# Kernel optimization log

Hardware: AMD Instinct MI355X
Metric: run time of the kernel (lower is better)

## Reference

```python
import jax, jax.numpy as jnp
from jax import lax

D_MODEL = 1024
BATCH = 2
SEQ = 8192
DEPTH = 2
DEC_BATCH = 32
DEC_SEQ = 4
PAST_LEN = 8192
PAGE_SIZE = 128

N_A_LAYERS = DEPTH // 2
N_B_LAYERS = DEPTH - N_A_LAYERS
GDN_HEADS = 8
GDN_DK = 128
GDN_DV = 128
GDN_QK_DIM = GDN_HEADS * GDN_DK
GDN_V_DIM = GDN_HEADS * GDN_DV
GDN_CONV_DIM = 2 * GDN_QK_DIM + GDN_V_DIM
GDN_PROJ = GDN_CONV_DIM + GDN_V_DIM + 2 * GDN_HEADS
CONV_W = 4
GDN_CHUNK = 64
NSA_HEADS = 16
NSA_KV_HEADS = 4
NSA_HPG = NSA_HEADS // NSA_KV_HEADS
NSA_DH = D_MODEL // NSA_HEADS
CMP_BLOCK = 32
CMP_STRIDE = 16
CMP_HIDDEN = NSA_DH
SEL_BLOCK = 64
N_SEL = 16
WINDOW = 512
Q_BLOCK = 128
NSA_QG = NSA_HEADS * NSA_DH + 3 * NSA_HEADS
NSA_KV_PROJ = 6 * NSA_KV_HEADS * NSA_DH
PEER_HEADS = 8
PEER_DQ = 256
PEER_HALF = PEER_DQ // 2
N_KEYS = 128
N_EXPERTS = N_KEYS * N_KEYS
PEER_TOPK = 16
PEER_TOKEN_BLOCK = 128
EPS = 1e-6
NEG = -1e30
BIG = 1e30


def rmsnorm(x, gain):
    xf = x.astype(jnp.float32)
    y = xf * lax.rsqrt(jnp.mean(xf * xf, axis=-1, keepdims=True) + EPS)
    return (y * gain.astype(jnp.float32)).astype(x.dtype)


def l2norm(x):
    xf = x.astype(jnp.float32)
    return xf * lax.rsqrt(jnp.sum(xf * xf, axis=-1, keepdims=True) + EPS)


def masked_softmax(s, mask):
    s = jnp.where(mask, s, NEG)
    m = jnp.max(s, axis=-1, keepdims=True)
    p = jnp.exp(s - m) * mask
    return p / jnp.maximum(jnp.sum(p, axis=-1, keepdims=True), 1e-30)


def alibi_slopes():
    h = jnp.arange(1, NSA_HEADS + 1, dtype=jnp.float32)
    return jnp.exp2(-8.0 * h / NSA_HEADS).reshape(NSA_KV_HEADS, NSA_HPG)


def short_conv(u, buf0, w):
    L = u.shape[1]
    buf = jnp.concatenate([buf0.astype(u.dtype), u], axis=1)
    y = sum(buf[:, i:i + L] * w[i] for i in range(CONV_W))
    return jax.nn.silu(y), buf[:, L:]


def gated_delta_rule(q, k, v, g, beta, s0):
    Bsz, L, H, DK = q.shape
    C = GDN_CHUNK if L % GDN_CHUNK == 0 else L
    n = L // C

    def chunks(t):
        t = t.reshape((Bsz, n, C, H) + t.shape[3:])
        return jnp.moveaxis(t, (1, 3), (0, 2))

    qc, kc, vc, gc, bc = chunks(q), chunks(k), chunks(v), chunks(g), chunks(beta)
    gcum = jnp.cumsum(gc, axis=-1)
    idx = jnp.arange(C)
    lower = idx[:, None] >= idx[None, :]
    strict = idx[:, None] > idx[None, :]
    diff = gcum[..., :, None] - gcum[..., None, :]
    decay = jnp.where(lower, jnp.exp(jnp.where(lower, diff, 0.0)), 0.0)
    kb = kc * bc[..., None]
    a_mat = jnp.where(strict, jnp.einsum('nbhik,nbhjk->nbhij', kb, kc) * decay, 0.0)
    eye = jnp.eye(C, dtype=jnp.float32)
    t_mat = lax.linalg.triangular_solve(eye + a_mat, jnp.broadcast_to(eye, a_mat.shape),
                                        left_side=True, lower=True, unit_diagonal=True)
    u = t_mat @ (vc * bc[..., None])
    w = t_mat @ (kb * jnp.exp(gcum)[..., None])
    qk = jnp.where(lower, jnp.einsum('nbhik,nbhjk->nbhij', qc, kc) * decay, 0.0)

    def step(S, xs):
        q_i, k_i, u_i, w_i, g_i, qk_i = xs
        v_new = u_i - w_i @ S
        o = (q_i * jnp.exp(g_i)[..., None]) @ S + qk_i @ v_new
        g_last = g_i[..., -1]
        k_dec = k_i * jnp.exp(g_last[..., None] - g_i)[..., None]
        S = S * jnp.exp(g_last)[..., None, None] + jnp.einsum('bhck,bhcv->bhkv', k_dec, v_new)
        return S, o

    S, o = lax.scan(step, s0, (qc, kc, u, w, gcum, qk))
    o = jnp.moveaxis(o, (0, 2), (1, 3)).reshape(Bsz, L, H, v.shape[-1])
    return o, S


def gdn_mixer(h, s0, conv0, w_in, conv_w, a_log, dt_bias, o_gain, w_out):
    B, L, _ = h.shape
    proj = h @ w_in
    qkv, conv_state = short_conv(proj[..., :GDN_CONV_DIM], conv0, conv_w)
    z = proj[..., GDN_CONV_DIM:GDN_CONV_DIM + GDN_V_DIM].reshape(B, L, GDN_HEADS, GDN_DV)
    a = proj[..., GDN_CONV_DIM + GDN_V_DIM:GDN_CONV_DIM + GDN_V_DIM + GDN_HEADS].astype(jnp.float32)
    b = proj[..., GDN_CONV_DIM + GDN_V_DIM + GDN_HEADS:].astype(jnp.float32)
    q = l2norm(qkv[..., :GDN_QK_DIM].reshape(B, L, GDN_HEADS, GDN_DK)) * (GDN_DK ** -0.5)
    k = l2norm(qkv[..., GDN_QK_DIM:2 * GDN_QK_DIM].reshape(B, L, GDN_HEADS, GDN_DK))
    v = qkv[..., 2 * GDN_QK_DIM:].reshape(B, L, GDN_HEADS, GDN_DV).astype(jnp.float32)
    g = -jnp.exp(a_log.astype(jnp.float32)) * jax.nn.softplus(a + dt_bias.astype(jnp.float32))
    beta = jax.nn.sigmoid(b)
    o, s_new = gated_delta_rule(q, k, v, g, beta, s0.astype(jnp.float32))
    o = rmsnorm(o, o_gain) * jax.nn.silu(z.astype(jnp.float32))
    return o.reshape(B, L, GDN_V_DIM).astype(h.dtype) @ w_out, s_new, conv_state


def peer(h, w_q, sub_keys, u, v):
    shape = h.shape
    flat = h.reshape(-1, D_MODEL)
    n = flat.shape[0]
    blk = PEER_TOKEN_BLOCK
    nb = -(-n // blk)
    flat = jnp.pad(flat, ((0, nb * blk - n), (0, 0))).reshape(nb, blk, D_MODEL)

    def block(hb):
        q = (hb @ w_q).reshape(blk, PEER_HEADS, 2, PEER_HALF)
        s = jnp.einsum('thpd,hpkd->thpk', q, sub_keys, preferred_element_type=jnp.float32)
        s1, i1 = lax.top_k(s[:, :, 0], PEER_TOPK)
        s2, i2 = lax.top_k(s[:, :, 1], PEER_TOPK)
        cand = (s1[..., :, None] + s2[..., None, :]).reshape(blk, PEER_HEADS, PEER_TOPK * PEER_TOPK)
        cidx = (i1[..., :, None] * N_KEYS + i2[..., None, :]).reshape(blk, PEER_HEADS, PEER_TOPK * PEER_TOPK)
        top_s, pos = lax.top_k(cand, PEER_TOPK)
        eidx = jnp.take_along_axis(cidx, pos, axis=-1)
        gate = jax.nn.softmax(top_s, axis=-1)
        ue = u[eidx]
        ve = v[eidx]
        act = jax.nn.gelu(jnp.einsum('td,thkd->thk', hb, ue, preferred_element_type=jnp.float32))
        return jnp.einsum('thk,thkd->td', (gate * act).astype(ve.dtype), ve,
                          preferred_element_type=jnp.float32)

    out = lax.map(block, flat).reshape(nb * blk, D_MODEL)[:n]
    return out.reshape(shape).astype(h.dtype)


def shared_kv_rows(x, kv_ln, kv_w, k_gain):
    B, L, _ = x.shape
    kv = (rmsnorm(x, kv_ln) @ kv_w).reshape(B, L, 6, NSA_KV_HEADS, NSA_DH)
    k_sel = rmsnorm(kv[:, :, 2], k_gain[1])
    k_win = rmsnorm(kv[:, :, 4], k_gain[2])
    rows = jnp.stack([kv[:, :, 0], kv[:, :, 1], k_sel, kv[:, :, 3]], axis=2)
    win = jnp.stack([k_win, kv[:, :, 5]], axis=2)
    return rows, win


def compress(seq, w1, pe, w2):
    B, T, G, Dh = seq.shape
    n_chunk = T // CMP_STRIDE
    c = seq[:, :n_chunk * CMP_STRIDE].reshape(B, n_chunk, CMP_STRIDE, G, Dh)
    first = jnp.einsum('bcrgd,rdh->bcgh', c, w1[:CMP_STRIDE])
    second = jnp.einsum('bcrgd,rdh->bcgh', c, w1[CMP_STRIDE:])
    pe_term = jnp.einsum('rd,rdh->h', pe, w1)
    hid = jax.nn.gelu(first[:, :-1] + second[:, 1:] + pe_term)
    return jnp.einsum('bcgh,hd->bcgd', hid, w2)


def nsa_context(rows, win_all, win_pos0, q_block, band_len, k_gain, phi_w1, phi_pe, phi_w2):
    B, T = rows.shape[:2]
    k_cmp = rmsnorm(compress(rows[:, :, 0], phi_w1[0], phi_pe[0], phi_w2[0]), k_gain[0])
    v_cmp = compress(rows[:, :, 1], phi_w1[1], phi_pe[1], phi_w2[1])
    n_cmp = k_cmp.shape[1]
    cmp_start = jnp.arange(n_cmp, dtype=jnp.int32) * CMP_STRIDE
    cmp_end = cmp_start + CMP_BLOCK - 1
    n_sel = -(-T // SEL_BLOCK)
    sel = jnp.pad(rows[:, :, 2:], ((0, 0), (0, n_sel * SEL_BLOCK - T), (0, 0), (0, 0), (0, 0)))
    sel = sel.reshape(B, n_sel, SEL_BLOCK, 2, NSA_KV_HEADS, NSA_DH).transpose(3, 0, 4, 1, 2, 5)
    sel_start = jnp.arange(n_sel, dtype=jnp.int32) * SEL_BLOCK
    overlap = ((cmp_start[:, None] < sel_start[None, :] + SEL_BLOCK)
               & (cmp_end[:, None] >= sel_start[None, :])).astype(jnp.float32)
    return (k_cmp, v_cmp, cmp_end, sel[0], sel[1], overlap,
            win_all[:, :, 0], win_all[:, :, 1], win_pos0, q_block, band_len)


def nsa_mixer(h, pos0, ctx, w_qg, q_gain, w_out):
    k_cmp, v_cmp, cmp_end, k_sel, v_sel, overlap, k_win, v_win, win_pos0, q_block, band_len = ctx
    B, L, _ = h.shape
    G, HPG, DH = NSA_KV_HEADS, NSA_HPG, NSA_DH
    nb = L // q_block
    proj = h @ w_qg
    q = rmsnorm(proj[..., :NSA_HEADS * DH].reshape(B, L, G, HPG, DH), q_gain)
    gates = jax.nn.sigmoid(proj[..., NSA_HEADS * DH:].astype(jnp.float32)).reshape(B, L, 3, G, HPG)
    q_b = q.reshape(B, nb, q_block, G, HPG, DH).swapaxes(0, 1)
    g_b = gates.reshape(B, nb, q_block, 3, G, HPG).swapaxes(0, 1)
    t_b = (pos0 + jnp.arange(L, dtype=jnp.int32)).reshape(nb, q_block)
    starts = jnp.arange(nb, dtype=jnp.int32) * q_block
    slopes = alibi_slopes()[None, None, :, :, None]
    n_sel = k_sel.shape[2]
    k_top = min(N_SEL, n_sel)
    blk_ids = jnp.arange(n_sel, dtype=jnp.int32)
    bi = jnp.arange(B)[:, None, None, None]
    gi = jnp.arange(G)[None, None, :, None]
    scale = NSA_DH ** -0.5

    def block(args):
        qq, gg, tt, st = args
        dist_c = (tt[:, None] - cmp_end[None, :]).astype(jnp.float32)
        s_c = jnp.einsum('bqgnd,bcgd->bqgnc', qq, k_cmp, preferred_element_type=jnp.float32) * scale
        s_c = s_c - slopes * dist_c[None, :, None, None, :]
        p_c = masked_softmax(s_c, (dist_c >= 0)[None, :, None, None, :])
        o_c = jnp.einsum('bqgnc,bcgd->bqgnd', p_c.astype(v_cmp.dtype), v_cmp,
                         preferred_element_type=jnp.float32)
        imp = jnp.einsum('bqgnc,cj->bqgj', p_c, overlap)
        cur = tt // SEL_BLOCK
        forced = ((blk_ids[None] == 0) | (blk_ids[None] == cur[:, None])
# ... rest of the reference not shown
```

## Files before the change

### kernel.hip

```cpp
#include <hip/hip_runtime.h>
#include <cstdio>
#include <cstdint>

constexpr int DM = 1024, PB = 2, PT = 8192, SB = 32, SL = 4, PAST = 8192, PAGE = 128;
constexpr int MP = PB * PT;
constexpr int MS = SB * SL;
constexpr int MTOK = MP + MS;
constexpr int GH = 8, GDK = 128, GDV = 128, GCONV = 3072, GPROJ = 4112, CHUNK = 64, NCH = PT / CHUNK;
constexpr int NH = 16, NG = 4, HPG = 4, DH = 64, NQG = 1072, NKV = 1536, NKVQ = 2816, NKVQ_REAL = 2608;
constexpr int WINDOW = 512, NSELP = 128, NSELS = 129, NCMP = 511;
constexpr int PEH = 8, PEDQ = 256, PEHALF = 128, NKEYS = 128, NEXP = 16384, PETOP = 16;
constexpr int NPAGES = PAST / PAGE;
constexpr float EPS = 1e-6f;

constexpr size_t O_YP = 0;
constexpr size_t O_YS = O_YP + (size_t)MP * DM;
constexpr size_t O_KVP = O_YS + (size_t)MS * DM;
constexpr size_t O_WINP = O_KVP + (size_t)MP * 1024;
constexpr size_t O_GDNP = O_WINP + (size_t)PB * 512 * 512;
constexpr size_t O_CONVP = O_GDNP + (size_t)PB * GH * 128 * 128;
constexpr size_t O_KVS = O_CONVP + (size_t)PB * 3 * GCONV;
constexpr size_t O_WINS = O_KVS + (size_t)MS * 1024;
constexpr size_t O_GDNS = O_WINS + (size_t)SB * 512 * 512;
constexpr size_t O_CONVS = O_GDNS + (size_t)SB * GH * 128 * 128;
// ... 83 lines not shown
#define DPP_HMIR 0x141
#define DPP_MIR 0x140
#define DPP_ROR4 0x124
#define DPP_ROR8 0x128
#if USE_PERMSWAP
#define PSWAP16(a, b) asm volatile("s_nop 1\n\tv_permlane16_swap_b32 %0, %1" : "+v"(a), "+v"(b))
#define PSWAP32(a, b) asm volatile("s_nop 1\n\tv_permlane32_swap_b32 %0, %1" : "+v"(a), "+v"(b))
__device__ __forceinline__ float x16_sum(float x) { unsigned a = __builtin_bit_cast(unsigned, x), b = a; PSWAP16(a, b); return __builtin_bit_cast(float, a) + __builtin_bit_cast(float, b); }
__device__ __forceinline__ float x32_sum(float x) { unsigned a = __builtin_bit_cast(unsigned, x), b = a; PSWAP32(a, b); return __builtin_bit_cast(float, a) + __builtin_bit_cast(float, b); }
__device__ __forceinline__ float x16_max(float x) { unsigned a = __builtin_bit_cast(unsigned, x), b = a; PSWAP16(a, b); return fmaxf(__builtin_bit_cast(float, a), __builtin_bit_cast(float, b)); }
__device__ __forceinline__ float x32_max(float x) { unsigned a = __builtin_bit_cast(unsigned, x), b = a; PSWAP32(a, b); return fmaxf(__builtin_bit_cast(float, a), __builtin_bit_cast(float, b)); }
__device__ __forceinline__ unsigned x16_umax(unsigned u) { unsigned a = u, b = u; PSWAP16(a, b); return a > b ? a : b; }
__device__ __forceinline__ unsigned x32_umax(unsigned u) { unsigned a = u, b = u; PSWAP32(a, b); return a > b ? a : b; }
#else
__device__ __forceinline__ float x16_sum(float x) { return x + __shfl_xor(x, 16); }
__device__ __forceinline__ float x32_sum(float x) { return x + __shfl_xor(x, 32); }
__device__ __forceinline__ float x16_max(float x) { return fmaxf(x, __shfl_xor(x, 16)); }
__device__ __forceinline__ float x32_max(float x) { return fmaxf(x, __shfl_xor(x, 32)); }
__device__ __forceinline__ unsigned x16_umax(unsigned u) { const unsigned o = __shfl_xor(u, 16); return u > o ? u : o; }
__device__ __forceinline__ unsigned x32_umax(unsigned u) { const unsigned o = __shfl_xor(u, 32); return u > o ? u : o; }
#endif
__device__ __forceinline__ float row_sum16(float x) { x += dpp_f<DPP_XOR1>(x); x += dpp_f<DPP_XOR2>(x); x += dpp_f<DPP_HMIR>(x); x += dpp_f<DPP_MIR>(x); return x; }
__device__ __forceinline__ float wave_sum(float v) { return x32_sum(x16_sum(row_sum16(v))); }
__device__ __forceinline__ float silu_f(float x) { return x / (1.f + __expf(-x)); }
__device__ __forceinline__ float sigmoid_f(float x) { return 1.f / (1.f + __expf(-x)); }
__device__ __forceinline__ float gelu_tanh(float x) {
    const float u = 0.7978845608028654f * (x + 0.044715f * x * x * x);
    const float e = __expf(2.f * u);
    const float th = 1.f - 2.f / (e + 1.f);
    return 0.5f * x * (1.f + th);
}
__device__ __forceinline__ bf16x8 ld8(const bf16* p) { return *(const bf16x8*)p; }
__device__ __forceinline__ bf16x8 ld8l(const LAS bf16* p) { return *(const LAS bf16x8*)p; }
#define MFMA16(a, b, c) __builtin_amdgcn_mfma_f32_16x16x32_bf16((a), (b), (c), 0, 0, 0)
__device__ __forceinline__ bf16x8 cvt8(f32x4 a, f32x4 b) {
    v4u r; r.x = pk2(a.x, a.y); r.y = pk2(a.z, a.w); r.z = pk2(b.x, b.y); r.w = pk2(b.z, b.w); return __builtin_bit_cast(bf16x8, r);
}

struct Frame {
    LAS unsigned char* lds;
    int tid, lane, wave, G, bid;
    const __attribute__((address_space(4))) char* ka;
    float* out;
    unsigned char* ws;
};
#define WSP(T, off) ((T*)(F.ws + (off)))
__device__ __forceinline__ const float* fin_(const __attribute__((address_space(4))) char* ka, int i) {
    const __attribute__((address_space(4))) char* p = ka; asm volatile("" : "+s"(p));
    return *(const float* const __attribute__((address_space(4)))*)(p + 8 * i);
}
#define FIN(i) fin_(F.ka, (i))
namespace pg8 {
// ... 238 lines not shown
    }
};
struct FnResid {
    float* XS; const float* baseP; const float* baseS;
    __device__ __forceinline__ const float* brow(int row) const { return row < MP ? baseP + (size_t)row * DM : baseS + (size_t)(row - MP) * DM; }
    __device__ __forceinline__ void e8(int row, int col, f32x4 a, f32x4 b) const {
        const float* br = brow(row) + col; float* o = XS + (size_t)row * DM + col;
        const f32x4 x0 = *(const f32x4*)br, x1 = *(const f32x4*)(br + 4);
        *(f32x4*)o = x0 + a; *(f32x4*)(o + 4) = x1 + b;
    }
    __device__ __forceinline__ void e4(int row, int col, f32x4 a) const {
        const float* br = brow(row) + col; float* o = XS + (size_t)row * DM + col;
        *(f32x4*)o = *(const f32x4*)br + a;
    }
};
struct FnF32 {
    float* O; int ld;
    __device__ __forceinline__ void e8(int row, int col, f32x4 a, f32x4 b) const { float* o = O + (size_t)row * ld + col; *(f32x4*)o = a; *(f32x4*)(o + 4) = b; }
    __device__ __forceinline__ void e4(int row, int col, f32x4 a) const { *(f32x4*)(O + (size_t)row * ld + col) = a; }
};
struct FnKvq {
    float* O; const float* ssq;
    __device__ __forceinline__ float rstd(int row) const { const f32x4 s0 = *(const f32x4*)(ssq + (size_t)row * 8), s1 = *(const f32x4*)(ssq + (size_t)row * 8 + 4);
        return 1.f / sqrtf((((s0.x + s0.y) + (s0.z + s0.w)) + ((s1.x + s1.y) + (s1.z + s1.w))) * (1.f / DM) + EPS); }
    __device__ __forceinline__ void e8(int row, int col, f32x4 a, f32x4 b) const {
        if (col < NKVQ_REAL) { const float rs = rstd(row); float* o = O + (size_t)row * NKVQ + col; *(f32x4*)o = a * rs; *(f32x4*)(o + 4) = b * rs; }
    }
    __device__ __forceinline__ void e4(int row, int col, f32x4 a) const {
        if (col < NKVQ_REAL) *(f32x4*)(O + (size_t)row * NKVQ + col) = a * rstd(row);
    }
};

template <class Fn>
__device__ __forceinline__ void skinny_gemm(Frame& F, const bf16* A, const bf16* Bt, int N, int row_base, const Fn& fn) {
    const int fr = F.lane & 15, fq = F.lane >> 4;
    const int nun = N / 16;
    for (int u = F.bid; u < nun; u += F.G) {
        const bf16* ap = Bt + (size_t)(u * 16 + fr) * DM + fq * 8;
        const bf16* bp = A + (size_t)(F.wave * 16 + fr) * DM + fq * 8;
        f32x4 acc = {0.f, 0.f, 0.f, 0.f};
#pragma unroll 8
        for (int ks = 0; ks < 32; ++ks) acc = MFMA16(ld8(ap + ks * 32), ld8(bp + ks * 32), acc);
        fn.e4(row_base + F.wave * 16 + fr, u * 16 + 4 * fq, acc);
    }
}

template <class Fn>
// ... 3 lines not shown
    pg8::gemm_phase<pg8::EpiFn<Fn>, pg8::StaticOrder, true, true>(F.lds, g, S, E);
    skinny_gemm(F, A + (size_t)MP * DM, Bt, N, MP, fn);
}

__device__ __forceinline__ void p0_transpose_item(const float* W, int N, bf16* WT, int row_off, const float* gain, LAS float* scr, int item, int lane) {
    const int nblk = (N + 31) / 32, kb = item / nblk, nb = item % nblk, k0 = 64 * kb, n0 = 32 * nb;
#pragma unroll 8
    for (int i = 0; i < 32; ++i) { const int kk = 2 * i + (lane >> 5); const int n = n0 + (lane & 31);
        float v = 0.f; if (n < N) { v = W[(size_t)(k0 + kk) * N + n]; if (gain) v *= gain[k0 + kk]; }
        scr[kk * 33 + (lane & 31)] = v; }
    LDS_WAIT(); asm volatile("" ::: "memory");
    const int c = lane & 7;
#pragma unroll
    for (int j = 0; j < 4; ++j) { const int n = (lane >> 3) + 8 * j; const LAS float* s = scr + (8 * c) * 33 + n;
        v4u o; o.x = pk2(s[0 * 33], s[1 * 33]); o.y = pk2(s[2 * 33], s[3 * 33]); o.z = pk2(s[4 * 33], s[5 * 33]); o.w = pk2(s[6 * 33], s[7 * 33]);
        if (n0 + n < N) *(v4u*)(WT + (size_t)(row_off + n0 + n) * DM + k0 + 8 * c) = o; }
    LDS_WAIT(); asm volatile("" ::: "memory");
}
__device__ __forceinline__ void rms_row_to_bf16(const float* xrow, bf16* orow, int lane) {
    const f32x4* xr = (const f32x4*)xrow + lane;
    f32x4 v[4]; float s = 0.f;
#pragma unroll
    for (int j = 0; j < 4; ++j) { v[j] = xr[64 * j]; s += (v[j].x * v[j].x + v[j].y * v[j].y) + (v[j].z * v[j].z + v[j].w * v[j].w); }
    const float rstd = 1.f / sqrtf(wave_sum(s) * (1.f / DM) + EPS);
    v2u* o8 = (v2u*)orow + lane;
#pragma unroll
    for (int j = 0; j < 4; ++j) { v2u w; w.x = pk2(v[j].x * rstd, v[j].y * rstd); w.y = pk2(v[j].z * rstd, v[j].w * rstd); o8[64 * j] = w; }
}
__device__ __forceinline__ const float* xin_row(Frame& F, int row) { return row < MP ? FIN(0) + (size_t)row * DM : FIN(1) + (size_t)(row - MP) * DM; }

__device__ __forceinline__ void peer_tables_to_fp8(Frame& F, size_t thr, size_t nthr, size_t lo = 0, size_t hi = (size_t)2 * NEXP * DM / 8) {
    const size_t gt = thr, NGT = nthr;
        for (int t = 0; t < 2; ++t) { const f32x4* src = (const f32x4*)FIN(27 + t); v2u* dst = (v2u*)WSP(unsigned char, t == 0 ? WS_PU : WS_PV); const float* pln = FIN(24);
            for (size_t i0 = lo + gt; i0 < hi; i0 += (size_t)4 * NGT) {
                f32x4 a[4], b[4];
#pragma unroll
                for (int u = 0; u < 4; ++u) { const size_t i = i0 + (size_t)u * NGT; if (i < hi) { a[u] = src[2 * i]; b[u] = src[2 * i + 1]; } }
#pragma unroll
                for (int u = 0; u < 4; ++u) { const size_t i = i0 + (size_t)u * NGT; if (i < hi) {
                    if (t == 0) { const float* gp = pln + ((i >> 21) << 10) + ((i & 127) << 3); a[u] = a[u] * *(const f32x4*)gp * 32.f; b[u] = b[u] * *(const f32x4*)(gp + 4) * 32.f; }
                    else { a[u] = a[u] * 16.f; b[u] = b[u] * 16.f; }
                    int w0 = __builtin_amdgcn_cvt_pk_fp8_f32(a[u].x, a[u].y, 0, false); w0 = __builtin_amdgcn_cvt_pk_fp8_f32(a[u].z, a[u].w, w0, true);
                    int w1 = __builtin_amdgcn_cvt_pk_fp8_f32(b[u].x, b[u].y, 0, false); w1 = __builtin_amdgcn_cvt_pk_fp8_f32(b[u].z, b[u].w, w1, true);
                    dst[((((i >> 21) * 8 + ((i & 127) >> 4)) * (size_t)NEXP + ((i >> 7) & (NEXP - 1))) << 4) + (i & 15)] = (v2u){(unsigned)w0, (unsigned)w1}; } } } }
}

constexpr int FD_BUF = 16384;
__device__ __forceinline__ void fs_direct_task(Frame& F, int task) {
    int lane_ = F.lane; asm volatile("" : "+v"(lane_));
    const int lane = lane_, w = F.wave, fr = lane & 15, fq = lane >> 4, kv = w >> 2, g = w & 3, bs = task >> 4, c0 = (task & 15) * 32;
    LAS unsigned char* L = F.lds; asm volatile("" : "+v"(L));
    const float* cache = FIN(2); const int* pt = (const int*)FIN(6) + bs * NPAGES;
    const float* base[2];
#pragma unroll
    for (int nt = 0; nt < 2; ++nt) { const int t0 = 16 * (c0 + 16 * nt + fr); base[nt] = cache + ((size_t)pt[t0 >> 7] * PAGE + (t0 & 127)) * 1024 + kv * 256 + g * 64 + 8 * fq; }
    const bf16* wsrc[2]; int wdst[2];
#pragma unroll
    for (int q = 0; q < 2; ++q) { const int item = F.tid + 512 * q, kvw = item >> 9, n = (item >> 2) & 127, kq = item & 3;
        wsrc[q] = WSP(bf16, WS_W1BD) + (size_t)(kvw * 128 + n) * 2048 + kvw * 1024 + 8 * kq; wdst[q] = ((kvw * 8 + (n >> 4)) * 64 + kq * 16 + (n & 15)) * 16; }
    f32x4 acc[2][8];
#pragma unroll
    for (int nt = 0; nt < 2; ++nt)
#pragma unroll
        for (int mt = 0; mt < 8; ++mt) acc[nt][mt] = (f32x4){0.f, 0.f, 0.f, 0.f};
    f32x4 S0[2][2], S1[2][2]; v4u wr[2];
#define FD_DATA(S, ks) do { const int ks_ = (ks) < 32 ? (ks) : 31; _Pragma("unroll") for (int nt_ = 0; nt_ < 2; ++nt_) { const float* p_ = base[nt_] + (ks_ >> 1) * 1024 + (ks_ & 1) * 32; S[nt_][0] = *(const f32x4*)p_; S[nt_][1] = *(const f32x4*)(p_ + 4); } } while (0)
#define FD_WLOAD(ks) do { const int ks_ = (ks) < 32 ? (ks) : 31; wr[0] = *(const v4u*)(wsrc[0] + 32 * ks_); wr[1] = *(const v4u*)(wsrc[1] + 32 * ks_); } while (0)
#define FD_WSTORE(buf) do { *(LAS v4u*)(L + (buf) * FD_BUF + wdst[0]) = wr[0]; *(LAS v4u*)(L + (buf) * FD_BUF + wdst[1]) = wr[1]; } while (0)
#define FD_STEP(S, ks, buf) do { bf16x8 b_[2]; _Pragma("unroll") for (int nt_ = 0; nt_ < 2; ++nt_) b_[nt_] = cvt8(S[nt_][0], S[nt_][1]); \
        FD_DATA(S, (ks) + 2); \
        _Pragma("unroll") for (int mt_ = 0; mt_ < 8; ++mt_) { const bf16x8 a_ = *(const LAS bf16x8*)(L + (buf) * FD_BUF + ((kv * 8 + mt_) * 64 + lane) * 16); \
            acc[0][mt_] = MFMA16(a_, b_[0], acc[0][mt_]); acc[1][mt_] = MFMA16(a_, b_[1], acc[1][mt_]); } \
        FD_WSTORE((buf) ^ 1); FD_WLOAD((ks) + 2); \
        __syncthreads(); } while (0)
    FD_WLOAD(0); FD_WSTORE(0); FD_WLOAD(1); FD_DATA(S0, 0); FD_DATA(S1, 1);
    __syncthreads();
#pragma unroll 1
    for (int ks = 0; ks < 32; ks += 2) { FD_STEP(S0, ks, 0); FD_STEP(S1, ks + 1, 1); }
#undef FD_DATA
#undef FD_WLOAD
#undef FD_WSTORE
#undef FD_STEP
    float* fs = WSP(float, WS_FS) + ((size_t)(bs * 4 + g) * 512 + c0 + fr) * 256 + kv * 128 + 4 * fq;
#pragma unroll
    for (int nt = 0; nt < 2; ++nt)
#pragma unroll
        for (int mt = 0; mt < 8; ++mt) *(f32x4*)(fs + (size_t)nt * 16 * 256 + 16 * mt) = acc[nt][mt];
    __syncthreads();
}

__device__ __forceinline__ void p0_prologue(Frame& F) {
    LAS float* scr = (LAS float*)(F.lds + F.wave * 16384);
    const int gw = F.bid * 8 + F.wave, NGW = F.G * 8;
    const int gt = F.bid * 512 + F.tid, NGT = F.G * 512;
    {
        constexpr int I_IN = 128 * 16, I_OA = 32 * 16, I_KV = 48 * 16, I_QG = 34 * 16, I_OB = 32 * 16, I_PQ = 64 * 16;
        constexpr int NITEMS = I_IN + I_OA + I_KV + I_QG + I_OB + 2 * I_PQ;
        for (int it = gw; it < NITEMS; it += NGW) {
            int r = it;
            if (r < I_IN) {
                const int kb = r / 128, nb = r % 128, k0 = 64 * kb, n0 = 32 * nb; const float* W = FIN(8); const float* gain = FIN(7);
#pragma unroll 8
                for (int i = 0; i < 32; ++i) { const int kk = 2 * i + (F.lane >> 5); scr[kk * 33 + (F.lane & 31)] = W[(size_t)(k0 + kk) * GPROJ + n0 + (F.lane & 31)] * gain[k0 + kk]; }
                LDS_WAIT(); asm volatile("" ::: "memory");
                const int c = F.lane & 7;
// ... 28 lines not shown
    {
        bf16* wbd = WSP(bf16, WS_W1BD);
        for (int i = gt; i < 256 * 2048; i += NGT) { const int n = i >> 11, col = i & 2047, kv = n >> 7, sec = (n >> 6) & 1, hh = n & 63;
            float v = 0.f; if ((col >> 10) == kv) { const int k = col & 1023, r = (k >> 6) + 16 * sec, d = k & 63; v = FIN(17)[(((size_t)kv * 32 + r) * 64 + d) * 64 + hh]; }
            wbd[i] = (bf16)f2bf(v); }
    }
    {
        const f32x4* src = (const f32x4*)FIN(3); f32x4* dst = (f32x4*)(F.out + O_WINS);
        const int per_b = 508 * 512 / 4;
        for (int i = gt; i < SB * per_b; i += NGT) { const int b = i / per_b, r = i % per_b; dst[(size_t)b * (512 * 512 / 4) + r] = src[(size_t)b * (512 * 512 / 4) + 4 * 512 / 4 + r]; }
    }
    for (int i = gt; i < SB * NG * 544 * 64; i += NGT) {
        const int d = i & 63, r = (i >> 6) % 544, bg = (i >> 6) / 544, g = bg & 3, b = bg >> 2;
        if (r < 512) { const float* cw = FIN(3) + (((size_t)b * 512 + r) * 2) * 256 + g * 64 + d;
            WSP(bf16, WS_SKWIN)[i] = (bf16)f2bf(cw[0]);
            WSP(bf16, WS_SVWINT)[((size_t)bg * 64 + d) * 544 + r] = (bf16)f2bf(cw[256]); }
        else if (r >= 516) { WSP(bf16, WS_SKWIN)[i] = 0; WSP(bf16, WS_SVWINT)[((size_t)bg * 64 + d) * 544 + r] = 0; }
    }
}

constexpr int P2_QS = 0, P2_KS = 17408, P2_KBGT = 34816, P2_VBT = 53248, P2_AM = 71680, P2_TB = 89088, P2_G = 98304, P2_TF = 99328, P2_XF = 116736;
constexpr int QS_LD = 136, KT_LD = 72, AM_LD = 68, TB_LD = 72;

__device__ __forceinline__ float softplus_f(float x) { return fmaxf(x, 0.f) + log1pf(expf(-fabsf(x))); }

__device__ __forceinline__ void p2_chunk(Frame& F, int unit) {
    const int c = unit & 127, h = (unit >> 7) & 7, b = unit >> 10;
    const int t0 = c * CHUNK, lane = F.lane, w = F.wave, fr = lane & 15, fq = lane >> 4;
    LAS unsigned char* L = F.lds; asm volatile("" : "+v"(L));
    LAS bf16* qs = (LAS bf16*)(L + P2_QS); LAS bf16* ks = (LAS bf16*)(L + P2_KS);
    LAS bf16* kbgT = (LAS bf16*)(L + P2_KBGT); LAS bf16* vbT = (LAS bf16*)(L + P2_VBT);
    LAS float* Am = (LAS float*)(L + P2_AM); LAS bf16* Tb = (LAS bf16*)(L + P2_TB);
    LAS float* Gs = (LAS float*)(L + P2_G);
    const bf16* PROJ = WSP(bf16, WS_PROJ); const bf16* XNA = WSP(bf16, WS_XNA); const float* WAB = WSP(float, WS_WAB);
    const size_t rowb = (size_t)b * PT;
    float beta_r[8];
    {
        f32x4 wa[4], wb[4];
        const float* pa = WAB + (size_t)h * DM + 8 * lane; const float* pb = WAB + (size_t)(8 + h) * DM + 8 * lane;
        wa[0] = *(const f32x4*)pa; wa[1] = *(const f32x4*)(pa + 4); wa[2] = *(const f32x4*)(pa + 512); wa[3] = *(const f32x4*)(pa + 516);
        wb[0] = *(const f32x4*)pb; wb[1] = *(const f32x4*)(pb + 4); wb[2] = *(const f32x4*)(pb + 512); wb[3] = *(const f32x4*)(pb + 516);
        const float Aneg = -expf(FIN(10)[h]), dtb = FIN(11)[h];
#pragma unroll
        for (int tk = 0; tk < 8; ++tk) {
            const int tok = 8 * w + tk; const bf16* xr = XNA + (rowb + t0 + tok) * DM + 8 * lane;
            const v4u x0 = *(const v4u*)xr, x1 = *(const v4u*)(xr + 512);
            float sa = 0.f, sb = 0.f;
#define ACC2(xw, wv0, wv1, i0) { const float lo = bflo(xw), hi = bfhi(xw); sa += lo * wv0[i0] + hi * wv0[i0 + 1]; sb += lo * wv1[i0] + hi * wv1[i0 + 1]; }
            ACC2(x0.x, wa[0], wb[0], 0) ACC2(x0.y, wa[0], wb[0], 2) ACC2(x0.z, wa[1], wb[1], 0) ACC2(x0.w, wa[1], wb[1], 2)
            ACC2(x1.x, wa[2], wb[2], 0) ACC2(x1.y, wa[2], wb[2], 2) ACC2(x1.z, wa[3], wb[3], 0) ACC2(x1.w, wa[3], wb[3], 2)
#undef ACC2
            sa = wave_sum(sa); sb = wave_sum(sb);
            const float g = Aneg * softplus_f(sa + dtb), be = 1.f / (1.f + expf(-sb));
            beta_r[tk] = be;
            if (lane == 0) { Gs[tok] = g; Gs[64 + tok] = be; }
        }
    }
#pragma unroll
    for (int p = 0; p < 3; ++p) {
        const int col0 = p * 1024 + h * 128 + 2 * lane;
        float cw0[4], cw1[4];
#pragma unroll
        for (int i = 0; i < 4; ++i) { const f32x2 cv = *(const f32x2*)(FIN(9) + (size_t)i * GCONV + col0); cw0[i] = cv.x; cw1[i] = cv.y; }
        unsigned xw[11];
#pragma unroll
        for (int rr = 0; rr < 11; ++rr) { const int t = t0 + 8 * w - 3 + rr; xw[rr] = (t >= 0) ? *(const unsigned*)(PROJ + (rowb + t) * 4096 + col0) : 0u; }
        if (c == 127 && w == 7) {
#pragma unroll
            for (int r = 0; r < 3; ++r) { float* o = F.out + O_CONVP + ((size_t)b * 3 + r) * GCONV + col0; o[0] = bflo(xw[8 + r]); o[1] = bfhi(xw[8 + r]); }
        }
#pragma unroll
        for (int tk = 0; tk < 8; ++tk) {
            const int tok = 8 * w + tk;
            float y0 = 0.f, y1 = 0.f;
#pragma unroll
            for (int i = 0; i < 4; ++i) { y0 += cw0[i] * bflo(xw[tk + i]); y1 += cw1[i] * bfhi(xw[tk + i]); }
            y0 = silu_f(y0); y1 = silu_f(y1);
            if (p < 2) {
                const float ss = wave_sum(y0 * y0 + y1 * y1);
                const float rs = (1.f / sqrtf(ss + EPS)) * (p == 0 ? 0.08838834764831845f : 1.f);
                *(LAS unsigned*)((p == 0 ? qs : ks) + tok * QS_LD + 2 * lane) = pk2(y0 * rs, y1 * rs);
            } else {
                vbT[(2 * lane) * KT_LD + tok] = (bf16)f2bf(y0 * beta_r[tk]); vbT[(2 * lane + 1) * KT_LD + tok] = (bf16)f2bf(y1 * beta_r[tk]);
            }
        }
    }
    __syncthreads();
    if (w == 0) { float g = Gs[lane];
#pragma unroll
        for (int o = 1; o < 64; o <<= 1) { const float up = __shfl_up(g, o); if (lane >= o) g += up; }
        Gs[128 + lane] = g; }
    __syncthreads();
    const float glast = Gs[128 + 63];
    const size_t chunk = (size_t)unit;
    if (w < 4) {
        const int mt = w;
        bf16x8 a[4];
#pragma unroll
        for (int kk = 0; kk < 4; ++kk) a[kk] = ld8l(ks + (16 * mt + fr) * QS_LD + 32 * kk + 8 * fq);
#pragma unroll
        for (int nt = 0; nt < 4; ++nt) {
            f32x4 acc = {0.f, 0.f, 0.f, 0.f};
            if (nt <= mt) {
// ... 132 lines not shown
#pragma unroll
        for (int r = 0; r < 3; ++r) buf[r] = FIN(5)[((size_t)bs * 3 + r) * GCONV + col];
#pragma unroll
        for (int i = 0; i < 4; ++i) buf[3 + i] = bf2f(PROJ[(row0 + i) * 4096 + col]);
#pragma unroll
        for (int r = 0; r < 3; ++r) F.out[O_CONVS + ((size_t)bs * 3 + r) * GCONV + col] = buf[4 + r];
        float cw[4];
#pragma unroll
        for (int i = 0; i < 4; ++i) cw[i] = FIN(9)[(size_t)i * GCONV + col];
#pragma unroll
        for (int i = 0; i < 4; ++i) { float y = 0.f;
#pragma unroll
            for (int k = 0; k < 4; ++k) y += cw[k] * buf[i + k];
            Y[(part * 4 + i) * 128 + cc] = silu_f(y); }
    }
    {
        const int i = w >> 1, which = w & 1; const bf16* xr = XNA + (row0 + i) * DM; const float* wr = WAB + (size_t)(which * 8 + h) * DM; float s = 0.f;
        for (int k = lane; k < DM; k += 64) s += bf2f(xr[k]) * wr[k];
        s = wave_sum(s); if (lane == 0) AB[which * 4 + i] = s;
    }
    __syncthreads();
    {
        const int part = w >> 2, i = w & 3; LAS float* y = Y + (part * 4 + i) * 128; const float a = y[lane], bq = y[64 + lane];
        const float ss = wave_sum(a * a + bq * bq); const float rs = (1.f / sqrtf(ss + EPS)) * (part == 0 ? 0.08838834764831845f : 1.f);
        y[lane] = a * rs; y[64 + lane] = bq * rs;
    }
    if (tid == 0) { const float Aneg = -expf(FIN(10)[h]), dtb = FIN(11)[h]; float gc = 0.f;
        for (int i = 0; i < 4; ++i) { const float g = Aneg * softplus_f(AB[i] + dtb); gc += g; AB[8 + i] = g; AB[12 + i] = 1.f / (1.f + expf(-AB[4 + i])); AB[16 + i] = gc; } }
    __syncthreads();
    {
#pragma unroll
        for (int pp = 0; pp < 4; ++pp) { const int pr = 4 * w + pp, which = pr >> 4, i = (pr >> 2) & 3, j = pr & 3;
            const LAS float* x = Y + ((which == 0 ? 1 : 0) * 4 + i) * 128; const LAS float* y = Y + (1 * 4 + j) * 128;
            float s = x[lane] * y[lane] + x[64 + lane] * y[64 + lane]; s = wave_sum(s); if (lane == 0) DOT[pr] = s; }
    }
    __syncthreads();
    float g_[4], be[4], gc[4];
#pragma unroll
    for (int i = 0; i < 4; ++i) { g_[i] = AB[8 + i]; be[i] = AB[12 + i]; gc[i] = AB[16 + i]; }
    float Tm[4][4];
    {
        float A[4][4];
#pragma unroll
        for (int i = 0; i < 4; ++i)
#pragma unroll
            for (int j = 0; j < 4; ++j) A[i][j] = (i > j) ? be[i] * DOT[i * 4 + j] * expf(gc[i] - gc[j]) : 0.f;
#pragma unroll
// ... 89 lines not shown
    for (int c = 0; c + 3 <= NCH; c += 3) {
        P3_STEP(R0, c);     P3_FETCH(R0, (c + 3 < NCH ? c + 3 : NCH - 1));
        P3_STEP(R1, c + 1); P3_FETCH(R1, (c + 4 < NCH ? c + 4 : NCH - 1));
        P3_STEP(R2, c + 2); P3_FETCH(R2, (c + 5 < NCH ? c + 5 : NCH - 1));
    }
    P3_STEP(R0, NCH - 2); P3_STEP(R1, NCH - 1);
#undef P3_FETCH
#undef P3_STEP
    float* So = F.out + O_GDNP + ((size_t)bh * 128) * 128;
#pragma unroll
    for (int n = 0; n < 2; ++n)
#pragma unroll
        for (int r = 0; r < 4; ++r) So[(size_t)(16 * w + 4 * fq + r) * 128 + 32 * s + 16 * n + fr] = Sacc[n][r];
}

__device__ __forceinline__ void p4_row(Frame& F, int row) {
    const int lane = F.lane;
    const float* o = WSP(float, WS_OGDN) + (size_t)row * DM + 16 * lane;
    const bf16* z = WSP(bf16, WS_PROJ) + (size_t)row * 4096 + 3072 + 16 * lane;
    f32x4 v[4]; float ss = 0.f;
#pragma unroll
    for (int j = 0; j < 4; ++j) { v[j] = *(const f32x4*)(o + 4 * j); ss += (v[j].x * v[j].x + v[j].y * v[j].y) + (v[j].z * v[j].z + v[j].w * v[j].w); }
    ss += dpp_f<DPP_XOR1>(ss); ss += dpp_f<DPP_XOR2>(ss); ss += dpp_f<DPP_HMIR>(ss);
    const float rstd = 1.f / sqrtf(ss * (1.f / 128.f) + EPS);
    const v4u z0 = *(const v4u*)z, z1 = *(const v4u*)(z + 8);
    const float* gn = FIN(12) + (16 * lane & 127);
    float zz[16] = {bflo(z0.x), bfhi(z0.x), bflo(z0.y), bfhi(z0.y), bflo(z0.z), bfhi(z0.z), bflo(z0.w), bfhi(z0.w),
                    bflo(z1.x), bfhi(z1.x), bflo(z1.y), bfhi(z1.y), bflo(z1.z), bfhi(z1.z), bflo(z1.w), bfhi(z1.w)};
    unsigned ow[8];
#pragma unroll
    for (int j = 0; j < 8; ++j) { const float a = v[j >> 1][(2 * j) & 3] * rstd * gn[2 * j] * silu_f(zz[2 * j]), bq = v[j >> 1][(2 * j + 1) & 3] * rstd * gn[2 * j + 1] * silu_f(zz[2 * j + 1]); ow[j] = pk2(a, bq); }
    v4u* dst = (v4u*)(WSP(bf16, WS_OG) + (size_t)row * DM + 16 * lane);
    dst[0] = (v4u){ow[0], ow[1], ow[2], ow[3]}; dst[1] = (v4u){ow[4], ow[5], ow[6], ow[7]};
}

typedef __bf16 bf16x2_t __attribute__((ext_vector_type(2)));
__device__ __forceinline__ float dot2_bf16(unsigned w, unsigned x, float acc) { return __builtin_amdgcn_fdot2_f32_bf16(__builtin_bit_cast(bf16x2_t, w), __builtin_bit_cast(bf16x2_t, x), acc, false); }
__device__ __forceinline__ float u2f(unsigned u) { return __builtin_bit_cast(float, u); }
__device__ __forceinline__ unsigned f2u(float f) { return __builtin_bit_cast(unsigned, f); }

constexpr int P8_MAXU = 4;
constexpr int P8_WAVE = P8_MAXU * 2048 + 1024;
constexpr int P8_TOP = 0;
constexpr int P8_TAB = 8 * P8_WAVE;
__device__ __forceinline__ void p8_init_tab(Frame& F) {
    LAS unsigned char* tab = F.lds + P8_TAB;
    if (F.tid < 64) { const int k = F.tid; int i = 0, j = 0;
// ... 234 lines not shown
#pragma unroll
        for (int i = 0; i < 2; ++i) sv[i] = swapsum32(r[2 * i], r[2 * i + 1]);
        const float y0 = x0 + sv[0], y1 = x1 + sv[1];
        if (mode == 0) {
            float* xs = xsb + (size_t)t * DM; xs[0] = y0; xs[8] = y1;
            bf16* xn = WSP(bf16, WS_XNA) + (size_t)t * DM + eoff; xn[0] = (bf16)f2bf(y0); xn[8] = (bf16)f2bf(y1);
            const float ss = wave_sum(y0 * y0 + y1 * y1);
            if (lane == 0) WSP(float, WS_SSQ)[(size_t)t * 8 + slice] = ss;
        } else {
            float* y = (t < MP ? F.out + O_YP + (size_t)t * DM : F.out + O_YS + (size_t)(t - MP) * DM) + eoff;
            y[0] = y0; y[8] = y1;
        }
        if (!more) break;
        t = tn; ia = nia; ib = nib; g0 = ng0; g1 = ng1; x0 = nx0; x1 = nx1;
#pragma unroll
        for (int x = 0; x < 8; ++x) pw[x] = npw[x];
    }
#undef P9V_META
}
#undef P9_GATHER

constexpr float QSCALE = 0.125f * 1.4426950408889634f;
constexpr int PP_VT = 0;
__device__ __forceinline__ float rms64(float v) { return 1.f / sqrtf(wave_sum(v * v) * (1.f / 64.f) + EPS); }

__device__ __forceinline__ void pp_q_row(Frame& F, int row, const float* kvq, const float qg) {
    const int lane = F.lane;
    bf16* qn = WSP(bf16, WS_QN) + (size_t)row * 1024;
#pragma unroll 4
    for (int hd = 0; hd < 16; ++hd) { const float v = kvq[NKV + hd * 64 + lane]; qn[hd * 64 + lane] = (bf16)f2bf(v * rms64(v) * qg); }
    if (lane < 48) WSP(float, WS_GATES)[(size_t)row * 48 + lane] = sigmoid_f(kvq[NKV + 1024 + lane]);
}
__device__ __forceinline__ f32x4 rms64x4(f32x4 v) { const float ss = row_sum16((v.x * v.x + v.y * v.y) + (v.z * v.z + v.w * v.w)); return v * (1.f / sqrtf(ss * (1.f / 64.f) + EPS)); }
__device__ __forceinline__ v2u pk4(f32x4 v) { return (v2u){pk2(v.x, v.y), pk2(v.z, v.w)}; }
__device__ __forceinline__ void pp_prompt_tile(Frame& F, int unit) {
    const int lane = F.lane, w = F.wave, b = unit >> 7, t0 = (unit & 127) * 64, g = lane >> 4, d4 = (lane & 15) * 4;
    LAS unsigned char* L = F.lds; asm volatile("" : "+v"(L));
    LAS bf16* vt = (LAS bf16*)(L + PP_VT);
    const f32x4 kg1 = *(const f32x4*)(FIN(16) + 64 + d4), kg2 = *(const f32x4*)(FIN(16) + 128 + d4), qg = *(const f32x4*)(FIN(22) + d4) * QSCALE;
#pragma unroll 1
    for (int rr = 0; rr < 8; ++rr) {
        const int tl = 8 * w + rr, t = t0 + tl, row = b * PT + t;
        const f32x4* kvq = (const f32x4*)(WSP(float, WS_KVQ) + (size_t)row * NKVQ) + lane;
        f32x4 v[6], q[4], gl = {0.f, 0.f, 0.f, 0.f};
#pragma unroll
        for (int sidx = 0; sidx < 6; ++sidx) v[sidx] = kvq[64 * sidx];
#pragma unroll
        for (int i = 0; i < 4; ++i) q[i] = kvq[64 * (6 + i)];
        if (lane < 12) gl = kvq[640];
        const f32x4 ks = rms64x4(v[2]) * kg1, kw = rms64x4(v[4]) * kg2;
        f32x4* okv = (f32x4*)(F.out + O_KVP + (size_t)row * 1024) + lane;
        okv[0] = v[0]; okv[64] = v[1]; okv[128] = ks; okv[192] = v[3];
        if (t >= PT - WINDOW) { f32x4* owin = (f32x4*)(F.out + O_WINP + ((size_t)b * 512 + (t - (PT - WINDOW))) * 512) + lane; owin[0] = kw; owin[64] = v[5]; }
        const size_t kidx = (((size_t)b * NG + g) * PT + t) * 64 + d4;
        *(v2u*)(WSP(bf16, WS_KSEL) + kidx) = pk4(ks); *(v2u*)(WSP(bf16, WS_KWIN) + kidx) = pk4(kw);
#pragma unroll
// ... 38 lines not shown
__device__ __forceinline__ void compress_finish(Frame& F, const f32x4 (&acc)[4], int kv, int blk, bf16* KC, bf16* VCT) {
    const int lane = F.lane, fr = lane & 15, fq = lane >> 4;
    const float* pet = WSP(float, WS_PETERM) + kv * 64;
    bf16x8 hb[2];
#pragma unroll
    for (int s = 0; s < 2; ++s) { f32x4 h0, h1;
#pragma unroll
        for (int r = 0; r < 4; ++r) { h0[r] = gelu_tanh(acc[2 * s][r] + pet[16 * (2 * s) + 4 * fq + r]); h1[r] = gelu_tanh(acc[2 * s + 1][r] + pet[16 * (2 * s + 1) + 4 * fq + r]); }
        hb[s] = cvt8(h0, h1); }
    const float* w2 = FIN(19) + (size_t)kv * 64 * 64;
    f32x4 o[4];
#pragma unroll
    for (int dt = 0; dt < 4; ++dt) { o[dt] = (f32x4){0.f, 0.f, 0.f, 0.f};
#pragma unroll
        for (int s = 0; s < 2; ++s) { f32x4 a0, a1;
#pragma unroll
            for (int jj = 0; jj < 4; ++jj) { a0[jj] = w2[(size_t)(16 * (2 * s) + 4 * fq + jj) * 64 + 16 * dt + fr]; a1[jj] = w2[(size_t)(16 * (2 * s + 1) + 4 * fq + jj) * 64 + 16 * dt + fr]; }
            o[dt] = MFMA16(cvt8(a0, a1), hb[s], o[dt]); } }
    if (kv == 0) {
        float ss = 0.f;
#pragma unroll
        for (int dt = 0; dt < 4; ++dt) ss += (o[dt][0] * o[dt][0] + o[dt][1] * o[dt][1]) + (o[dt][2] * o[dt][2] + o[dt][3] * o[dt][3]);
        ss = x32_sum(x16_sum(ss));
        const float rstd = 1.f / sqrtf(ss * (1.f / 64.f) + EPS);
        const float* kg0 = FIN(16);
        if (blk < NCMP) {
#pragma unroll
            for (int dt = 0; dt < 4; ++dt) { const int d = 16 * dt + 4 * fq; v2u ov; ov.x = pk2(o[dt][0] * rstd * kg0[d], o[dt][1] * rstd * kg0[d + 1]); ov.y = pk2(o[dt][2] * rstd * kg0[d + 2], o[dt][3] * rstd * kg0[d + 3]);
                *(v2u*)(KC + (size_t)blk * 64 + d) = ov; }
        } else {
#pragma unroll
            for (int dt = 0; dt < 4; ++dt) *(v2u*)(KC + (size_t)blk * 64 + 16 * dt + 4 * fq) = (v2u){0u, 0u};
        }
    } else {
#pragma unroll
        for (int dt = 0; dt < 4; ++dt)
#pragma unroll
            for (int r = 0; r < 4; ++r) VCT[(size_t)(16 * dt + 4 * fq + r) * 512 + blk] = (blk < NCMP) ? (bf16)f2bf(o[dt][r]) : (bf16)0;
    }
}

template <class RowP>
__device__ __forceinline__ void compress_part(Frame& F, const RowP& rowp, int kv, int j, int r_lo, int r_hi, f32x4 (&acc)[4]) {
    const int lane = F.lane, fr = lane & 15, fq = lane >> 4;
    const bf16* W1 = WSP(bf16, WS_W1T) + (size_t)kv * 64 * 2048 + (size_t)fr * 2048 + 8 * fq;
    const int blk = 16 * j + fr;
#pragma unroll
// ... 745 lines not shown
```

Baseline: 2.662 ms.

## Use hardware rcp/rsq intrinsics and restructure FD loop to load full rows

Replaces IEEE division, 1/sqrtf, expf and log1pf in silu, sigmoid, gelu, softplus and the RMS-norm helpers with hardware rcp/rsq and fast exp/log builtins. Separately, the FD GEMM loop now loads two k-steps (one whole 1024-float row pair) per data fetch and runs two MFMA k-steps per row, halving loop iterations and giving wider prefetch. The cost is slightly lower numerical accuracy, and the wider prefetch holds more registers.

After: 2.614 ms. Within noise of the previous version (-1.8%).

```diff
diff --git a/kernel.hip b/kernel.hip
--- a/kernel.hip
+++ b/kernel.hip
@@ -129,12 +129,14 @@
 #endif
 __device__ __forceinline__ float row_sum16(float x) { x += dpp_f<DPP_XOR1>(x); x += dpp_f<DPP_XOR2>(x); x += dpp_f<DPP_HMIR>(x); x += dpp_f<DPP_MIR>(x); return x; }
 __device__ __forceinline__ float wave_sum(float v) { return x32_sum(x16_sum(row_sum16(v))); }
-__device__ __forceinline__ float silu_f(float x) { return x / (1.f + __expf(-x)); }
-__device__ __forceinline__ float sigmoid_f(float x) { return 1.f / (1.f + __expf(-x)); }
+__device__ __forceinline__ float frcp(float x) { return __builtin_amdgcn_rcpf(x); }
+__device__ __forceinline__ float frsq(float x) { return __builtin_amdgcn_rsqf(x); }
+__device__ __forceinline__ float silu_f(float x) { return x * frcp(1.f + __expf(-x)); }
+__device__ __forceinline__ float sigmoid_f(float x) { return frcp(1.f + __expf(-x)); }
 __device__ __forceinline__ float gelu_tanh(float x) {
     const float u = 0.7978845608028654f * (x + 0.044715f * x * x * x);
     const float e = __expf(2.f * u);
-    const float th = 1.f - 2.f / (e + 1.f);
+    const float th = 1.f - 2.f * frcp(e + 1.f);
     return 0.5f * x * (1.f + th);
 }
 __device__ __forceinline__ bf16x8 ld8(const bf16* p) { return *(const bf16x8*)p; }
@@ -419,7 +421,7 @@
 struct FnKvq {
     float* O; const float* ssq;
     __device__ __forceinline__ float rstd(int row) const { const f32x4 s0 = *(const f32x4*)(ssq + (size_t)row * 8), s1 = *(const f32x4*)(ssq + (size_t)row * 8 + 4);
-        return 1.f / sqrtf((((s0.x + s0.y) + (s0.z + s0.w)) + ((s1.x + s1.y) + (s1.z + s1.w))) * (1.f / DM) + EPS); }
+        return frsq((((s0.x + s0.y) + (s0.z + s0.w)) + ((s1.x + s1.y) + (s1.z + s1.w))) * (1.f / DM) + EPS); }
     __device__ __forceinline__ void e8(int row, int col, f32x4 a, f32x4 b) const {
         if (col < NKVQ_REAL) { const float rs = rstd(row); float* o = O + (size_t)row * NKVQ + col; *(f32x4*)o = a * rs; *(f32x4*)(o + 4) = b * rs; }
     }
@@ -469,7 +471,7 @@
     f32x4 v[4]; float s = 0.f;
 #pragma unroll
     for (int j = 0; j < 4; ++j) { v[j] = xr[64 * j]; s += (v[j].x * v[j].x + v[j].y * v[j].y) + (v[j].z * v[j].z + v[j].w * v[j].w); }
-    const float rstd = 1.f / sqrtf(wave_sum(s) * (1.f / DM) + EPS);
+    const float rstd = frsq(wave_sum(s) * (1.f / DM) + EPS);
     v2u* o8 = (v2u*)orow + lane;
 #pragma unroll
     for (int j = 0; j < 4; ++j) { v2u w; w.x = pk2(v[j].x * rstd, v[j].y * rstd); w.y = pk2(v[j].z * rstd, v[j].w * rstd); o8[64 * j] = w; }
@@ -510,24 +512,28 @@
     for (int nt = 0; nt < 2; ++nt)
 #pragma unroll
         for (int mt = 0; mt < 8; ++mt) acc[nt][mt] = (f32x4){0.f, 0.f, 0.f, 0.f};
-    f32x4 S0[2][2], S1[2][2]; v4u wr[2];
-#define FD_DATA(S, ks) do { const int ks_ = (ks) < 32 ? (ks) : 31; _Pragma("unroll") for (int nt_ = 0; nt_ < 2; ++nt_) { const float* p_ = base[nt_] + (ks_ >> 1) * 1024 + (ks_ & 1) * 32; S[nt_][0] = *(const f32x4*)p_; S[nt_][1] = *(const f32x4*)(p_ + 4); } } while (0)
+    f32x4 S0[2][4], S1[2][4]; v4u wr[2];
+#define FD_DATA(S, r) do { const int r_ = (r) < 16 ? (r) : 15; _Pragma("unroll") for (int nt_ = 0; nt_ < 2; ++nt_) { const float* p_ = base[nt_] + r_ * 1024; \
+        S[nt_][0] = *(const f32x4*)p_; S[nt_][1] = *(const f32x4*)(p_ + 4); S[nt_][2] = *(const f32x4*)(p_ + 32); S[nt_][3] = *(const f32x4*)(p_ + 36); } } while (0)
 #define FD_WLOAD(ks) do { const int ks_ = (ks) < 32 ? (ks) : 31; wr[0] = *(const v4u*)(wsrc[0] + 32 * ks_); wr[1] = *(const v4u*)(wsrc[1] + 32 * ks_); } while (0)
 #define FD_WSTORE(buf) do { *(LAS v4u*)(L + (buf) * FD_BUF + wdst[0]) = wr[0]; *(LAS v4u*)(L + (buf) * FD_BUF + wdst[1]) = wr[1]; } while (0)
-#define FD_STEP(S, ks, buf) do { bf16x8 b_[2]; _Pragma("unroll") for (int nt_ = 0; nt_ < 2; ++nt_) b_[nt_] = cvt8(S[nt_][0], S[nt_][1]); \
-        FD_DATA(S, (ks) + 2); \
+#define FD_KSTEP(bq, ks, buf) do { \
         _Pragma("unroll") for (int mt_ = 0; mt_ < 8; ++mt_) { const bf16x8 a_ = *(const LAS bf16x8*)(L + (buf) * FD_BUF + ((kv * 8 + mt_) * 64 + lane) * 16); \
-            acc[0][mt_] = MFMA16(a_, b_[0], acc[0][mt_]); acc[1][mt_] = MFMA16(a_, b_[1], acc[1][mt_]); } \
+            acc[0][mt_] = MFMA16(a_, bq[0], acc[0][mt_]); acc[1][mt_] = MFMA16(a_, bq[1], acc[1][mt_]); } \
         FD_WSTORE((buf) ^ 1); FD_WLOAD((ks) + 2); \
         __syncthreads(); } while (0)
+#define FD_ROW(S, r) do { bf16x8 b0_[2], b1_[2]; _Pragma("unroll") for (int nt_ = 0; nt_ < 2; ++nt_) { b0_[nt_] = cvt8(S[nt_][0], S[nt_][1]); b1_[nt_] = cvt8(S[nt_][2], S[nt_][3]); } \
+        FD_DATA(S, (r) + 2); \
+        FD_KSTEP(b0_, 2 * (r), 0); FD_KSTEP(b1_, 2 * (r) + 1, 1); } while (0)
     FD_WLOAD(0); FD_WSTORE(0); FD_WLOAD(1); FD_DATA(S0, 0); FD_DATA(S1, 1);
     __syncthreads();
 #pragma unroll 1
-    for (int ks = 0; ks < 32; ks += 2) { FD_STEP(S0, ks, 0); FD_STEP(S1, ks + 1, 1); }
+    for (int r = 0; r < 16; r += 2) { FD_ROW(S0, r); FD_ROW(S1, r + 1); }
+#undef FD_KSTEP
+#undef FD_ROW
 #undef FD_DATA
 #undef FD_WLOAD
 #undef FD_WSTORE
-#undef FD_STEP
     float* fs = WSP(float, WS_FS) + ((size_t)(bs * 4 + g) * 512 + c0 + fr) * 256 + kv * 128 + 4 * fq;
 #pragma unroll
     for (int nt = 0; nt < 2; ++nt)
@@ -602,7 +608,7 @@
 constexpr int P2_QS = 0, P2_KS = 17408, P2_KBGT = 34816, P2_VBT = 53248, P2_AM = 71680, P2_TB = 89088, P2_G = 98304, P2_TF = 99328, P2_XF = 116736;
 constexpr int QS_LD = 136, KT_LD = 72, AM_LD = 68, TB_LD = 72;
 
-__device__ __forceinline__ float softplus_f(float x) { return fmaxf(x, 0.f) + log1pf(expf(-fabsf(x))); }
+__device__ __forceinline__ float softplus_f(float x) { return fmaxf(x, 0.f) + __logf(1.f + __expf(-fabsf(x))); }
 
 __device__ __forceinline__ void p2_chunk(Frame& F, int unit) {
     const int c = unit & 127, h = (unit >> 7) & 7, b = unit >> 10;
@@ -631,7 +637,7 @@
             ACC2(x1.x, wa[2], wb[2], 0) ACC2(x1.y, wa[2], wb[2], 2) ACC2(x1.z, wa[3], wb[3], 0) ACC2(x1.w, wa[3], wb[3], 2)
 #undef ACC2
             sa = wave_sum(sa); sb = wave_sum(sb);
-            const float g = Aneg * softplus_f(sa + dtb), be = 1.f / (1.f + expf(-sb));
+            const float g = Aneg * softplus_f(sa + dtb), be = sigmoid_f(sb);
             beta_r[tk] = be;
             if (lane == 0) { Gs[tok] = g; Gs[64 + tok] = be; }
         }
@@ -658,7 +664,7 @@
             y0 = silu_f(y0); y1 = silu_f(y1);
             if (p < 2) {
                 const float ss = wave_sum(y0 * y0 + y1 * y1);
-                const float rs = (1.f / sqrtf(ss + EPS)) * (p == 0 ? 0.08838834764831845f : 1.f);
+                const float rs = (frsq(ss + EPS)) * (p == 0 ? 0.08838834764831845f : 1.f);
                 *(LAS unsigned*)((p == 0 ? qs : ks) + tok * QS_LD + 2 * lane) = pk2(y0 * rs, y1 * rs);
             } else {
                 vbT[(2 * lane) * KT_LD + tok] = (bf16)f2bf(y0 * beta_r[tk]); vbT[(2 * lane + 1) * KT_LD + tok] = (bf16)f2bf(y1 * beta_r[tk]);
@@ -837,7 +843,7 @@
     __syncthreads();
     {
         const int part = w >> 2, i = w & 3; LAS float* y = Y + (part * 4 + i) * 128; const float a = y[lane], bq = y[64 + lane];
-        const float ss = wave_sum(a * a + bq * bq); const float rs = (1.f / sqrtf(ss + EPS)) * (part == 0 ? 0.08838834764831845f : 1.f);
+        const float ss = wave_sum(a * a + bq * bq); const float rs = (frsq(ss + EPS)) * (part == 0 ? 0.08838834764831845f : 1.f);
         y[lane] = a * rs; y[64 + lane] = bq * rs;
     }
     if (tid == 0) { const float Aneg = -expf(FIN(10)[h]), dtb = FIN(11)[h]; float gc = 0.f;
@@ -973,7 +979,7 @@
 #pragma unroll
     for (int j = 0; j < 4; ++j) { v[j] = *(const f32x4*)(o + 4 * j); ss += (v[j].x * v[j].x + v[j].y * v[j].y) + (v[j].z * v[j].z + v[j].w * v[j].w); }
     ss += dpp_f<DPP_XOR1>(ss); ss += dpp_f<DPP_XOR2>(ss); ss += dpp_f<DPP_HMIR>(ss);
-    const float rstd = 1.f / sqrtf(ss * (1.f / 128.f) + EPS);
+    const float rstd = frsq(ss * (1.f / 128.f) + EPS);
     const v4u z0 = *(const v4u*)z, z1 = *(const v4u*)(z + 8);
     const float* gn = FIN(12) + (16 * lane & 127);
     float zz[16] = {bflo(z0.x), bfhi(z0.x), bflo(z0.y), bfhi(z0.y), bflo(z0.z), bfhi(z0.z), bflo(z0.w), bfhi(z0.w),
@@ -1254,7 +1260,7 @@
 
 constexpr float QSCALE = 0.125f * 1.4426950408889634f;
 constexpr int PP_VT = 0;
-__device__ __forceinline__ float rms64(float v) { return 1.f / sqrtf(wave_sum(v * v) * (1.f / 64.f) + EPS); }
+__device__ __forceinline__ float rms64(float v) { return frsq(wave_sum(v * v) * (1.f / 64.f) + EPS); }
 
 __device__ __forceinline__ void pp_q_row(Frame& F, int row, const float* kvq, const float qg) {
     const int lane = F.lane;
@@ -1263,7 +1269,7 @@
     for (int hd = 0; hd < 16; ++hd) { const float v = kvq[NKV + hd * 64 + lane]; qn[hd * 64 + lane] = (bf16)f2bf(v * rms64(v) * qg); }
     if (lane < 48) WSP(float, WS_GATES)[(size_t)row * 48 + lane] = sigmoid_f(kvq[NKV + 1024 + lane]);
 }
-__device__ __forceinline__ f32x4 rms64x4(f32x4 v) { const float ss = row_sum16((v.x * v.x + v.y * v.y) + (v.z * v.z + v.w * v.w)); return v * (1.f / sqrtf(ss * (1.f / 64.f) + EPS)); }
+__device__ __forceinline__ f32x4 rms64x4(f32x4 v) { const float ss = row_sum16((v.x * v.x + v.y * v.y) + (v.z * v.z + v.w * v.w)); return v * (frsq(ss * (1.f / 64.f) + EPS)); }
 __device__ __forceinline__ v2u pk4(f32x4 v) { return (v2u){pk2(v.x, v.y), pk2(v.z, v.w)}; }
 __device__ __forceinline__ void pp_prompt_tile(Frame& F, int unit) {
     const int lane = F.lane, w = F.wave, b = unit >> 7, t0 = (unit & 127) * 64, g = lane >> 4, d4 = (lane & 15) * 4;
@@ -1348,7 +1354,7 @@
 #pragma unroll
         for (int dt = 0; dt < 4; ++dt) ss += (o[dt][0] * o[dt][0] + o[dt][1] * o[dt][1]) + (o[dt][2] * o[dt][2] + o[dt][3] * o[dt][3]);
         ss = x32_sum(x16_sum(ss));
-        const float rstd = 1.f / sqrtf(ss * (1.f / 64.f) + EPS);
+        const float rstd = frsq(ss * (1.f / 64.f) + EPS);
         const float* kg0 = FIN(16);
         if (blk < NCMP) {
 #pragma unroll
```
